# Kernel tuning notes

Measured on AMD Instinct MI355X. Metric: run time of the kernel, lower is better.

The kernel has to match this reference:

```python
"""Hybrid diffusion/flow-matching backbone block over latent tokens with a context prefix.

One trunk layer (DEPTH) in the parallel-branch style (Griffin/Hawk-type merge):
  latent sub-layer 1: h = adaLN(RMSNorm(x)); ONE combined projection h @ w_in whose columns
     feed (a) bidirectional multi-scale retention (RetNet, chunkwise-recurrent form, 2-D axial
     rotary on q/k, per-head RMS group norm, swish output gate), (b) chunked gMLP spatial
     gating (u * (W_s LN(v) + b), W_s a full 128x128 position mixer per channel group), and
     (c) one per-channel sigmoid merge gate per branch; each branch is projected to D_MODEL,
     merged by the gates, then ONE output projection; gated residual add.
  latent sub-layer 2: adaLN(RMSNorm(x)) -> SwiGLU FFN; gated residual add.
  final RMSNorm.
Context tokens share the layer weights, are modulated by c_ctx, and only read context; the
retention latent scans start from the final context states of their own direction.

Inputs: x (BATCH, SEQ, D_MODEL), c (BATCH, D_MODEL), ctx (BATCH, CTX_LEN, D_MODEL),
c_ctx (D_MODEL,), per-layer weights stacked on a leading DEPTH axis.
Output: latent stream (BATCH, SEQ, D_MODEL).
"""
import jax, jax.numpy as jnp
from jax import lax

D_MODEL = 2048
BATCH = 8
SEQ = 2048
DEPTH = 1

CTX_LEN = 256
GRID_W = 64
RET_HEADS = 8
RET_DK = 256
RET_DV = 256
RET_QK = RET_HEADS * RET_DK
RET_VW = RET_HEADS * RET_DV
RET_CHUNK = 128
ROPE_FREQS = RET_DK // 4
ROPE_BASE = 10000.0
SG_GROUPS = 8
SG_CHUNK = 128
SG_WIDTH = 2048
SG_GD = SG_WIDTH // SG_GROUPS
FFN_HIDDEN = -(-8 * D_MODEL // (3 * 256)) * 256
EPS = 1e-6
Q_OFF = 0
K_OFF = Q_OFF + RET_QK
V_OFF = K_OFF + RET_QK
G_OFF = V_OFF + RET_VW
U_OFF = G_OFF + RET_VW
VS_OFF = U_OFF + SG_WIDTH
GR_OFF = VS_OFF + SG_WIDTH
GS_OFF = GR_OFF + D_MODEL
D_IN = GS_OFF + D_MODEL


F32 = jnp.float32


def rmsnorm(x, g):
    xf = x.astype(F32)
    y = xf * lax.rsqrt(jnp.mean(xf * xf, axis=-1, keepdims=True) + EPS)
    return (y * g.astype(F32)).astype(x.dtype)


def layernorm(x, g, b):
    xf = x.astype(F32)
    mu = jnp.mean(xf, axis=-1, keepdims=True)
    var = jnp.mean(jnp.square(xf - mu), axis=-1, keepdims=True)
    y = (xf - mu) * lax.rsqrt(var + EPS)
    return (y * g.astype(F32) + b.astype(F32)).astype(x.dtype)


def adaln(cond, w_mod, b_mod):
    return jnp.split(jax.nn.silu(cond) @ w_mod + b_mod, 6, axis=-1)


def modulate(h, shift, scale):
    return h * (1.0 + scale) + shift


def rope_tables(L):
    rows = L // GRID_W
    row = jnp.repeat(jnp.arange(rows), GRID_W)
    col = jnp.tile(jnp.arange(GRID_W), rows)
    freq = ROPE_BASE ** (-jnp.arange(ROPE_FREQS, dtype=F32) / ROPE_FREQS)
    ang = jnp.stack([row, col], axis=-1).astype(F32)[:, :, None] * freq
    return jnp.cos(ang), jnp.sin(ang)


def apply_rope(x, cos, sin):
    B, L, H, Dk = x.shape
    xb = x.reshape(B, L, H, 2, 2, ROPE_FREQS)
    x1, x2 = xb[..., 0, :], xb[..., 1, :]
    c = cos[None, :, None]
    s = sin[None, :, None]
    return jnp.stack([x1 * c - x2 * s, x2 * c + x1 * s], axis=-2).reshape(B, L, H, Dk).astype(x.dtype)


def log_decay(logit):
    return -jax.nn.softplus(-logit.astype(F32))


def retention_scan(q, k, v, lg, s0, include_diag):
    B, H, L, _ = q.shape
    Dv = v.shape[-1]
    C = RET_CHUNK
    n = L // C

    def chunks(t):
        return jnp.moveaxis(t.reshape(B, H, n, C, t.shape[-1]), 2, 0)

    idx = jnp.arange(C, dtype=F32)
    diff = idx[:, None] - idx[None, :]
    mask = (diff >= 0) if include_diag else (diff > 0)
    decay_in = jnp.where(mask, jnp.exp(lg[:, None, None] * jnp.maximum(diff, 0.0)), 0.0)
    q_dec = jnp.exp(lg[:, None] * (idx + 1.0))[None, :, :, None]
    k_dec = jnp.exp(lg[:, None] * (C - 1.0 - idx))[None, :, :, None]
    c_dec = jnp.exp(lg * C)[None, :, None, None]

    def step(S, qkv):
        qc, kc, vc = qkv
        scores = jnp.einsum('bhid,bhjd->bhij', qc, kc) * decay_in
        out = (jnp.einsum('bhij,bhje->bhie', scores, vc)
               + jnp.einsum('bhid,bhde->bhie', qc, S) * q_dec)
        S = S * c_dec + jnp.einsum('bhjd,bhje->bhde', kc * k_dec, vc)
        return S, out

    _, out = lax.scan(step, s0, (chunks(q), chunks(k), chunks(v)))
    return jnp.moveaxis(out, 0, 2).reshape(B, H, L, Dv)


def bidirectional_retention(q, k, v, lg_f, lg_b, s_f, s_b):
    q, k, v = (jnp.swapaxes(t.astype(F32), 1, 2) for t in (q, k, v))
    flip = lambda t: jnp.flip(t, axis=2)
    fwd = retention_scan(q, k, v, lg_f, s_f, True)
    bwd = flip(retention_scan(flip(q), flip(k), flip(v), lg_b, s_b, False))
    return jnp.swapaxes(fwd + bwd, 1, 2)


def context_states(k, v, lg_f, lg_b):
    Lc = k.shape[2]
    j = jnp.arange(Lc, dtype=F32)
    w_f = jnp.exp(lg_f[:, None] * (Lc - 1.0 - j))[None, :, :, None]
    w_b = jnp.exp(lg_b[:, None] * j)[None, :, :, None]
    s_f = jnp.einsum('bhld,bhle->bhde', k * w_f, v)
    s_b = jnp.einsum('bhld,bhle->bhde', k * w_b, v)
    return s_f, s_b


def spatial_gating(u, vs, ln_g, ln_b, w_s, b_s):
    B, L, _ = u.shape
    n = L // SG_CHUNK
    vn = layernorm(vs, ln_g, ln_b).reshape(B, n, SG_CHUNK, SG_GROUPS, SG_GD)
    mixed = jnp.einsum('gij,bnjgd->bnigd', w_s, vn) + b_s.T[None, None, :, :, None]
    return u * mixed.reshape(B, L, SG_WIDTH)


def token_mixer(h, s_f, s_b, rope, w_in, lg_f, lg_b, sg_ln_g, sg_ln_b, sg_w, sg_b,
                w_ret_o, w_sg_o, w_out):
    B, L, _ = h.shape
    p = h @ w_in
    q = p[..., Q_OFF:K_OFF].reshape(B, L, RET_HEADS, RET_DK)
    k = p[..., K_OFF:V_OFF].reshape(B, L, RET_HEADS, RET_DK) * (RET_DK ** -0.5)
    v = p[..., V_OFF:G_OFF].reshape(B, L, RET_HEADS, RET_DV)
    g_ret = p[..., G_OFF:U_OFF]
    u = jax.nn.gelu(p[..., U_OFF:VS_OFF])
    vs = jax.nn.gelu(p[..., VS_OFF:GR_OFF])
    gate_r = jax.nn.sigmoid(p[..., GR_OFF:GS_OFF].astype(F32))
    gate_s = jax.nn.sigmoid(p[..., GS_OFF:D_IN].astype(F32))
    if rope is not None:
        q = apply_rope(q, *rope)
        k = apply_rope(k, *rope)
    ret = bidirectional_retention(q, k, v, lg_f, lg_b, s_f, s_b)
    ret = ret * lax.rsqrt(jnp.mean(ret * ret, axis=-1, keepdims=True) + EPS)
    ret = ret.reshape(B, L, RET_VW) * jax.nn.silu(g_ret)
    y_ret = ret @ w_ret_o
    y_sg = spatial_gating(u, vs, sg_ln_g, sg_ln_b, sg_w, sg_b) @ w_sg_o
    return (gate_r * y_ret + gate_s * y_sg) @ w_out


def swiglu(h, w_ffn_in, w_ffn_out):
    a, b = jnp.split(h @ w_ffn_in, 2, axis=-1)
    return (jax.nn.silu(a) * b) @ w_ffn_out


def setup_inputs(seed: int = 0) -> dict:
    key = jax.random.key(seed)
    ks = jax.random.split(key, 24)
    nrm = lambda k, shape, s: jax.random.normal(k, shape, F32) * s
    base_logit = jnp.log(2.0 ** (5.0 + jnp.arange(RET_HEADS, dtype=F32)) - 1.0)
    return {
        "x": nrm(ks[0], (BATCH, SEQ, D_MODEL), 1.0),
        "c": nrm(ks[1], (BATCH, D_MODEL), 1.0),
        "ctx": nrm(ks[2], (BATCH, CTX_LEN, D_MODEL), 1.0),
        "c_ctx": nrm(ks[3], (D_MODEL,), 1.0),
        "w_mod": nrm(ks[4], (DEPTH, D_MODEL, 6 * D_MODEL), 0.5 * D_MODEL ** -0.5),
        "b_mod": nrm(ks[5], (DEPTH, 6 * D_MODEL), 0.01),
        "norm1_g": 1.0 + nrm(ks[6], (DEPTH, D_MODEL), 0.02),
        "w_in": nrm(ks[7], (DEPTH, D_MODEL, D_IN), D_MODEL ** -0.5),
        "ret_decay_fwd": base_logit[None] + nrm(ks[8], (DEPTH, RET_HEADS), 0.1),
        "ret_decay_bwd": base_logit[None] + nrm(ks[9], (DEPTH, RET_HEADS), 0.1),
        "sg_ln_g": 1.0 + nrm(ks[10], (DEPTH, SG_WIDTH), 0.02),
        "sg_ln_b": nrm(ks[11], (DEPTH, SG_WIDTH), 0.02),
        "sg_w": nrm(ks[12], (DEPTH, SG_GROUPS, SG_CHUNK, SG_CHUNK), 0.5 * SG_CHUNK ** -0.5),
        "sg_b": 1.0 + nrm(ks[13], (DEPTH, SG_GROUPS, SG_CHUNK), 0.02),
        "w_ret_o": nrm(ks[14], (DEPTH, RET_VW, D_MODEL), RET_VW ** -0.5),
        "w_sg_o": nrm(ks[15], (DEPTH, SG_WIDTH, D_MODEL), SG_WIDTH ** -0.5),
        "w_out": nrm(ks[16], (DEPTH, D_MODEL, D_MODEL), D_MODEL ** -0.5),
        "norm2_g": 1.0 + nrm(ks[17], (DEPTH, D_MODEL), 0.02),
        "w_ffn_in": nrm(ks[18], (DEPTH, D_MODEL, 2 * FFN_HIDDEN), D_MODEL ** -0.5),
        "w_ffn_out": nrm(ks[19], (DEPTH, FFN_HIDDEN, D_MODEL), FFN_HIDDEN ** -0.5),
        "final_norm_g": 1.0 + nrm(ks[20], (D_MODEL,), 0.02),
    }


def reference(x, c, ctx, c_ctx, w_mod, b_mod, norm1_g, w_in, ret_decay_fwd, ret_decay_bwd,
              sg_ln_g, sg_ln_b, sg_w, sg_b, w_ret_o, w_sg_o, w_out, norm2_g,
              w_ffn_in, w_ffn_out, final_norm_g):
    B, L, _ = x.shape
    rope = rope_tables(L)
    ctx_s = ctx
    for l in range(DEPTH):
        sh1, sc1, gt1, sh2, sc2, gt2 = (t[:, None, :] for t in adaln(c, w_mod[l], b_mod[l]))
        csh1, csc1, cgt1, csh2, csc2, cgt2 = adaln(c_ctx, w_mod[l], b_mod[l])
        lg_f = log_decay(ret_decay_fwd[l])
        lg_b = log_decay(ret_decay_bwd[l])
        mixer_params = (w_in[l], lg_f, lg_b, sg_ln_g[l], sg_ln_b[l], sg_w[l], sg_b[l],
                        w_ret_o[l], w_sg_o[l], w_out[l])

        hc = modulate(rmsnorm(ctx_s, norm1_g[l]), csh1, csc1)
        Lc = hc.shape[1]
        kc = (hc @ w_in[l][:, K_OFF:V_OFF]).reshape(B, Lc, RET_HEADS, RET_DK) * (RET_DK ** -0.5)
        vc = (hc @ w_in[l][:, V_OFF:G_OFF]).reshape(B, Lc, RET_HEADS, RET_DV)
        s_f, s_b = context_states(jnp.swapaxes(kc.astype(F32), 1, 2),
                                  jnp.swapaxes(vc.astype(F32), 1, 2), lg_f, lg_b)

        h = modulate(rmsnorm(x, norm1_g[l]), sh1, sc1)
        x = x + gt1 * token_mixer(h, s_f, s_b, rope, *mixer_params)
        h2 = modulate(rmsnorm(x, norm2_g[l]), sh2, sc2)
        x = x + gt2 * swiglu(h2, w_ffn_in[l], w_ffn_out[l])

        if l < DEPTH - 1:
            zero = jnp.zeros((B, RET_HEADS, RET_DK, RET_DV), F32)
            ctx_s = ctx_s + cgt1 * token_mixer(hc, zero, zero, None, *mixer_params)
            hc2 = modulate(rmsnorm(ctx_s, norm2_g[l]), csh2, csc2)
            ctx_s = ctx_s + cgt2 * swiglu(hc2, w_ffn_in[l], w_ffn_out[l])
    return rmsnorm(x, final_norm_g)
```

## Files before the change

### kernel.hip

```cpp
#include <hip/hip_runtime.h>
#include <hip/hip_cooperative_groups.h>
#include <cstdio>
#include <cstdint>
namespace cg = cooperative_groups;

#define LAS __attribute__((address_space(3)))
typedef unsigned short bf16_t;
typedef short bf16x8 __attribute__((ext_vector_type(8)));
typedef short s16x4 __attribute__((ext_vector_type(4)));
typedef short v4i16_t __attribute__((ext_vector_type(4)));
typedef float f32x2 __attribute__((ext_vector_type(2)));
typedef float f32x4 __attribute__((ext_vector_type(4)));
typedef float f32x16 __attribute__((ext_vector_type(16)));
typedef unsigned u32x2 __attribute__((ext_vector_type(2)));
typedef unsigned u32x4 __attribute__((ext_vector_type(4)));
typedef __bf16 bf16x2_t __attribute__((ext_vector_type(2)));

constexpr int DM = 2048, NB = 8, SEQ = 2048, MTOK = NB * SEQ, LCTX = 256, MCTX = NB * LCTX, NH = 8, DIN = 16384, FF = 5632, NMOD = 12288;
constexpr float EPS = 1e-6f;
constexpr size_t MiB = 1u << 20;
constexpr size_t WS_MOD = 0, WS_ROPE = 512 * 1024, WS_SGW = 576 * 1024;
constexpr size_t WS_WF1 = 1 * MiB, WS_WF2 = 45 * MiB, WS_W3 = 67 * MiB, WS_Q = 91 * MiB, WS_WIN = 155 * MiB, WS_H = 219 * MiB, WS_K = 291 * MiB, WS_V = 355 * MiB,
                 WS_KC = 419 * MiB, WS_VC = 427 * MiB, WS_G = 435 * MiB, WS_ST = 499 * MiB, WS_END = 531 * MiB;
constexpr size_t WS_T = WS_WIN, WS_HID = WS_WIN;
constexpr int LDS_BYTES = 153600;
constexpr int LDS_XCH = 131072, LDS_XS = 147456, LDS_STATS = 148480, LDS_BARST = 149504;
constexpr size_t WS_BAR = 896 * 1024;

__device__ __forceinline__ unsigned cvtpk(float lo, float hi) { f32x2 v = {lo, hi}; bf16x2_t b = __builtin_convertvector(v, bf16x2_t); return __builtin_bit_cast(unsigned, b); }
__device__ __forceinline__ float bflo(unsigned w) { return __uint_as_float(w << 16); }
__device__ __forceinline__ float bfhi(unsigned w) { return __uint_as_float(w & 0xffff0000u); }
__device__ __forceinline__ float bf2f(bf16_t b) { return __uint_as_float(((unsigned)b) << 16); }
__device__ __forceinline__ float fast_sigmoid(float x) { return __builtin_amdgcn_rcpf(1.0f + __builtin_amdgcn_exp2f(-1.4426950408889634f * x)); }
__device__ __forceinline__ float fast_silu(float x) { return x * fast_sigmoid(x); }
__device__ __forceinline__ float fast_gelu(float x) { const float z = 0.7978845608028654f * (x + 0.044715f * x * x * x); return x * fast_sigmoid(2.0f * z); }
__device__ __forceinline__ float wave_sum(float v) {
#pragma unroll
    for (int o = 1; o < 64; o <<= 1) v += __shfl_xor(v, o);
    return v;
}

namespace pg8 {
constexpr int BM = 256, BK = 64, HALF = 128, HTB = HALF * BK * 2, STAGE_BYTES = 8 * HTB, NXCD = 8, WGM = 8;
__host__ __device__ __forceinline__ int lds_byte(int r, int c) { const int st = (r >> 4) * 2 + (c >> 5), rr = r & 15, cc = c & 31, ob = rr * 64 + cc * 2; return st * 1024 + (ob ^ (((ob >> 9) & 1) << 5)); }
__host__ __device__ __forceinline__ void stage_rc(int b, int& R, int& C) { const int st = b / 1024, sb = b % 1024, swz = sb ^ (((sb >> 9) & 1) << 5); R = (st >> 1) * 16 + swz / 64; C = (st & 1) * 32 + (swz % 64) / 2; }
__host__ __device__ __forceinline__ int perm32(int rho) { const int n = rho >> 4, i = rho & 15; return 8 * (i >> 2) + 4 * n + (i & 3); }

struct Unit { int pm, pn, which; };
struct Gemm { const bf16_t* A; const bf16_t* Bt; const bf16_t* A2; const bf16_t* Bt2; int K; };

struct Order {
    int nM, nN, pn0, nwg, G, c, nextra, dual;
    __device__ void init(int nM_, int nN_, int pn0_, int nextra_, int G_, int c_, int dual_ = 0) { nM = nM_; nN = nN_; pn0 = pn0_; nwg = nM * nN; nextra = nextra_; G = G_; c = c_; dual = dual_; }
    __device__ bool next(int i, Unit& u) const {
        u.which = dual ? (i & 1) : 0; if (dual) i >>= 1;
        long L = (long)i * G + c;
        if (L < nwg) {
            int wgid = (int)L; { const int q = nwg / NXCD, r = nwg % NXCD, xcd = wgid % NXCD, off = wgid / NXCD; wgid = (xcd < r ? xcd * (q + 1) : r * (q + 1) + (xcd - r) * q) + off; }
            const int nig = WGM * nN, gid = wgid / nig, fm = gid * WGM, gsz = (nM - fm) < WGM ? (nM - fm) : WGM;
            u.pm = fm + ((wgid % nig) % gsz); u.pn = pn0 + (wgid % nig) / gsz; return true;
        }
        L -= nwg;
        if (L < nextra) { u.pm = 64 + (int)(L & 7); u.pn = 8 + (int)(L >> 3); return true; }
        return false;
    }
};

template <class Epi>
__device__ __forceinline__ void gemm_phase(LAS unsigned char* lds, const Gemm g, const Order& S, const Epi& E) {
    int tid_ = threadIdx.x; asm volatile("" : "+v"(tid_));
    const int tid = tid_, wid = __builtin_amdgcn_readfirstlane(tid >> 6), lane = tid & 63, wr = wid >> 2, wc = wid & 3, fr = lane & 15, fq = lane >> 4;
    const int K = g.K, nt = K / BK;
    unsigned voffA[2], voffB[2];
#pragma unroll
    for (int i = 0; i < 2; ++i) { int R, C; stage_rc(tid * 16 + i * 8192, R, C); const int Rb = (R & ~31) + perm32(R & 31);
        voffA[i] = (unsigned)(R * K + C) * 2u; voffB[i] = (unsigned)(Rb * K + C) * 2u; }
    const size_t kstep = (size_t)(BK * 2);
    const size_t hstep = (size_t)HALF * K * 2;
    const size_t tstep = 2 * hstep;
    const unsigned ldsw = (unsigned)wid * 1024u;
    const int aoff = lds_byte(wr * 64 + fr, fq * 8), boff = lds_byte(wc * 32 + fr, fq * 8);
#define PG8_SA(b, h) (((b) * 2 + (h)) * HTB)
#define PG8_SB(b, h) ((4 + (b) * 2 + (h)) * HTB)
#define PG8_STAGE(bufoff, gbase, voff) do { _Pragma("unroll") for (int _i = 0; _i < 2; ++_i) \
        __builtin_amdgcn_global_load_lds((const unsigned*)((const char*)(gbase) + (voff)[_i]), (LAS unsigned*)(lds + (bufoff) + ldsw + _i * 8192), 16, 0, 0); } while (0)
#define PG8_LDA(dst, b, h) do { _Pragma("unroll") for (int m = 0; m < 4; ++m) _Pragma("unroll") for (int k = 0; k < 2; ++k) dst[m][k] = *(const LAS bf16x8*)(lds + PG8_SA(b, h) + aoff + m * 2048 + k * 1024); } while (0)
#define PG8_LDB(dst, b, h) do { _Pragma("unroll") for (int n = 0; n < 2; ++n) _Pragma("unroll") for (int k = 0; k < 2; ++k) dst[n][k] = *(const LAS bf16x8*)(lds + PG8_SB(b, h) + boff + n * 2048 + k * 1024); } while (0)
#define PG8_MMA(ai, bj, At, Bt) do { __builtin_amdgcn_s_setprio(1); _Pragma("unroll") for (int m = 0; m < 4; ++m) _Pragma("unroll") for (int n = 0; n < 2; ++n) _Pragma("unroll") for (int k = 0; k < 2; ++k) \
        acc[ai][bj][m][n] = __builtin_amdgcn_mfma_f32_16x16x32_bf16(Bt[n][k], At[m][k], acc[ai][bj][m][n], 0, 0, 0); __builtin_amdgcn_s_setprio(0); } while (0)
#define PG8_WAIT_V(n) asm volatile("s_waitcnt vmcnt(" #n ")" ::: "memory")
#define PG8_WAIT_L(n) asm volatile("s_waitcnt lgkmcnt(" #n ")" ::: "memory")
#define PG8_BAR __builtin_amdgcn_s_barrier()
#define PG8_SCHED __builtin_amdgcn_sched_barrier(0)
    Unit cur, nxt; int ui = 0;
    if (!S.next(0, cur)) return;
    f32x4 acc[2][2][4][2];
#pragma unroll
    for (int a = 0; a < 2; ++a)
#pragma unroll
        for (int b = 0; b < 2; ++b)
#pragma unroll
            for (int m = 0; m < 4; ++m)
#pragma unroll
                for (int n = 0; n < 2; ++n) acc[a][b][m][n] = (f32x4){0.f, 0.f, 0.f, 0.f};
    bf16x8 At[4][2], B0[2][2], B1[2][2];
    const char* cA = (const char*)(cur.which ? g.A2 : g.A) + (size_t)cur.pm * tstep; const char* cB = (const char*)(cur.which ? g.Bt2 : g.Bt) + (size_t)cur.pn * tstep;
// ... 348 lines not shown
    if (kt < c.kend) ret_issue<true>(lds + 32768 + (kt & 1) * 65536, c.Vl0 + (size_t)(kt * 64) * DM, wid, lane);
    const LAS unsigned char* Kl = lds + (kt & 1) * 65536;
    int krow = 32 * c.hf + c.r; asm volatile("" : "+v"(krow));
    const LAS unsigned char* kb = Kl + krow * 512; const int cx = ((krow & 15) ^ c.h) << 4;
    f32x16 st;
#pragma unroll
    for (int i = 0; i < 16; ++i) st[i] = 0.f;
    bf16x8 kf[2][4];
#define RET_PIN asm volatile("" ::: "memory")
#define RET_SB __builtin_amdgcn_sched_barrier(0)
#define RET_KREAD(g) do { _Pragma("unroll") for (int j = 0; j < 4; ++j) kf[(g) & 1][j] = *(const LAS bf16x8*)(kb + ((32 * (4 * (g) + j)) ^ cx)); RET_PIN; } while (0)
#define RET_KMMA(g) do { _Pragma("unroll") for (int j = 0; j < 4; ++j) st = MFMA32(kf[(g) & 1][j], qf[4 * (g) + j], st); } while (0)
    RET_KREAD(0); RET_SB;
    RET_KREAD(1); RET_KMMA(0); RET_SB;
    RET_KREAD(2); RET_KMMA(1); RET_SB;
    RET_KREAD(3); RET_KMMA(2); RET_SB;
    if (PV) {
        const LAS unsigned char* Vl = lds + 32768 + ((kt + 1) & 1) * 65536;
        int vb = c.vlane; asm volatile("" : "+v"(vb));
        const LAS unsigned char* vbase = Vl + vb;
        const LAS unsigned char* pbase = xch + c.pbx;
        const int vo0 = ((0 ^ c.tq) & 3) << 6, vo1 = ((1 ^ c.tq) & 3) << 6, vo2 = ((2 ^ c.tq) & 3) << 6, vo3 = ((3 ^ c.tq) & 3) << 6;
        s16x4 vlo[2][4], vhi[2][4]; bf16x8 pf[2];
#define RET_VREAD(g) do { const LAS unsigned char* _p = vbase + ((g) * 16) * 512; pf[(g) & 1] = *(const LAS bf16x8*)(pbase + (g) * 1024); \
            vlo[(g) & 1][0] = vtr(_p + vo0); vhi[(g) & 1][0] = vtr(_p + vo0 + 4096); vlo[(g) & 1][1] = vtr(_p + vo1); vhi[(g) & 1][1] = vtr(_p + vo1 + 4096); \
            vlo[(g) & 1][2] = vtr(_p + vo2); vhi[(g) & 1][2] = vtr(_p + vo2 + 4096); vlo[(g) & 1][3] = vtr(_p + vo3); vhi[(g) & 1][3] = vtr(_p + vo3 + 4096); RET_PIN; } while (0)
#define RET_VMMA(g) do { _Pragma("unroll") for (int d = 0; d < 4; ++d) O[d] = MFMA32(pf[(g) & 1], __builtin_shufflevector(vlo[(g) & 1][d], vhi[(g) & 1][d], 0, 1, 2, 3, 4, 5, 6, 7), O[d]); } while (0)
        RET_VREAD(0); RET_KMMA(3); RET_SB;
        RET_VREAD(1); RET_VMMA(0); RET_SB;
        RET_VREAD(2); RET_VMMA(1); RET_SB;
        RET_VREAD(3); RET_VMMA(2); RET_SB;
        RET_VMMA(3); RET_SB;
#undef RET_VREAD
#undef RET_VMMA
    } else {
        RET_KMMA(3); RET_SB;
    }
#undef RET_KREAD
#undef RET_KMMA
#undef RET_SB
#undef RET_PIN
    {
        const int k0 = kt * 64 + 32 * c.hf;
        if (!CTX) {
            const int d0 = c.iabs - (k0 + 4 * c.h);
            if (k0 != c.qr0) {
                const bool fwd = c.qr0 > k0;
                const float m = fwd ? c.gi : c.gb, m8 = fwd ? c.gi8 : c.gb8;
                float w[4]; w[0] = __builtin_amdgcn_exp2f((float)d0 * (fwd ? c.lf2 : -c.lb2)); w[1] = w[0] * m; w[2] = w[1] * m; w[3] = w[2] * m;
#pragma unroll
                for (int q4 = 0; q4 < 4; ++q4) {
#pragma unroll
                    for (int e = 0; e < 4; ++e) { st[4 * q4 + e] *= w[e]; w[e] *= m8; } }
            } else {
#pragma unroll
                for (int i = 0; i < 16; ++i) { const int dist = d0 - ((i & 3) + 8 * (i >> 2)); const float fd = (float)dist; st[i] *= __builtin_amdgcn_exp2f(fd * (dist >= 0 ? c.lf2 : -c.lb2)); }
            }
        } else {
            const int l0 = (kt - 32) * 64 + 32 * c.hf + 4 * c.h;
            float wf[4], wb[4];
            wf[0] = __builtin_amdgcn_exp2f(c.lf2 * (float)(c.iabs + LCTX - l0)); wf[1] = wf[0] * c.gi; wf[2] = wf[1] * c.gi; wf[3] = wf[2] * c.gi;
            wb[0] = __builtin_amdgcn_exp2f(c.lb2 * (float)(SEQ + l0 - c.iabs)); wb[1] = wb[0] * c.gb; wb[2] = wb[1] * c.gb; wb[3] = wb[2] * c.gb;
#pragma unroll
            for (int q4 = 0; q4 < 4; ++q4) {
#pragma unroll
                for (int e = 0; e < 4; ++e) { st[4 * q4 + e] *= wf[e] + wb[e]; wf[e] *= c.gi8; wb[e] *= c.gb8; } }
        }
    }
    u32x4 p0, p1;
    p0.x = cvtpk(st[0], st[1]); p0.y = cvtpk(st[2], st[3]); p0.z = cvtpk(st[4], st[5]); p0.w = cvtpk(st[6], st[7]);
    p1.x = cvtpk(st[8], st[9]); p1.y = cvtpk(st[10], st[11]); p1.z = cvtpk(st[12], st[13]); p1.w = cvtpk(st[14], st[15]);
    asm volatile("s_waitcnt lgkmcnt(0)" ::: "memory");
    __builtin_amdgcn_s_barrier();
    asm volatile("" ::: "memory");
    *(LAS u32x4*)(xch + c.myx) = p0; *(LAS u32x4*)(xch + c.myx + 1024) = p1;
}

__device__ __forceinline__ void retention_unit(LAS unsigned char* lds, const Args& a, int b, int hh, int qb, int wid, int lane) {
    unsigned char* ws = a.ws;
    bf16_t* Qp = (bf16_t*)(ws + WS_Q); const bf16_t* Kp = (const bf16_t*)(ws + WS_K); const bf16_t* Vp = (const bf16_t*)(ws + WS_V);
    const bf16_t* Gp = (const bf16_t*)(ws + WS_G);
    asm volatile("" : "+v"(lane));
    const int r = lane & 31, h = lane >> 5, rg = wid >> 1, hf = wid & 1;
    const int ch = qb >> 3, kbeg = 16 * ch;
    RetC c; c.kend = kbeg + 16;
    c.lf2 = -log1pf(expf(-a.dec_f[hh])) * 1.4426950408889634f; c.lb2 = -log1pf(expf(-a.dec_b[hh])) * 1.4426950408889634f;
    c.iabs = qb * 128 + rg * 32 + r; c.qr0 = qb * 128 + rg * 32; c.r = r; c.h = h; c.hf = hf;
    c.gi = exp2f(-c.lf2); { const float t2 = c.gi * c.gi, t4 = t2 * t2; c.gi8 = t4 * t4; } c.gb = exp2f(c.lb2); { const float t2 = c.gb * c.gb, t4 = t2 * t2; c.gb8 = t4 * t4; }
#define RET_UNI(x) x = __uint_as_float(__builtin_amdgcn_readfirstlane(__float_as_uint(x)))
    RET_UNI(c.lf2); RET_UNI(c.lb2); RET_UNI(c.gi); RET_UNI(c.gi8); RET_UNI(c.gb); RET_UNI(c.gb8);
#undef RET_UNI
    bf16x8 qf[16];
    { const bf16_t* qp = Qp + (size_t)(b * SEQ + c.iabs) * DM + hh * 256 + 8 * h;
#pragma unroll
      for (int s = 0; s < 16; ++s) qf[s] = *(const bf16x8*)(qp + 16 * s); }
    f32x16 O[4];
#pragma unroll
    for (int d = 0; d < 4; ++d)
#pragma unroll
        for (int i = 0; i < 16; ++i) O[d][i] = 0.f;
    c.Kl0 = Kp + (size_t)(b * SEQ) * DM + hh * 256; c.Vl0 = Vp + (size_t)(b * SEQ) * DM + hh * 256;
    const int tq = (lane & 15) >> 2, tp = lane & 3, g16 = (lane >> 4) & 1;
    c.tq = tq; c.vlane = (4 * h + tq) * 512 + (2 * g16 + (tp >> 1)) * 16 + (tp & 1) * 8 + hf * 256;
    c.myx = ((wid * 2) * 64 + lane) * 16; c.pbx = (((wid & ~1) * 2) * 64 + lane) * 16;
    ret_issue<false>(lds, c.Kl0 + (size_t)(kbeg * 64) * DM, wid, lane);
    ret_iter<false, false>(lds, c, kbeg, O, qf, wid, lane);
#pragma unroll 1
    for (int kt = kbeg + 1; kt <= kbeg + 16; ++kt) ret_iter<true, false>(lds, c, kt, O, qf, wid, lane);
    {
        const bf16_t* ST = (const bf16_t*)(ws + WS_ST) + (size_t)((b * 8 + hh) * 4) * 65536;
        const int g16 = (lane >> 4) & 1, tp = lane & 3, tq = c.tq;
        const unsigned l0 = (unsigned)(__UINTPTR_TYPE__)lds;
#pragma unroll 1
        for (int dir = 0; dir < 2; ++dir) {
            __syncthreads();
            const bf16_t* S = ST + (size_t)(dir * 2 + ch) * 65536;
            { const int row0 = 32 * wid + (lane >> 5), pc = lane & 31;
              const bf16_t* sp = S + (size_t)row0 * 256; unsigned ld = l0 + wid * 16384;
#pragma unroll 1
              for (int cc = 0; cc < 16; ++cc) { const int lc = pc ^ (((2 * cc + (lane >> 5)) & 3) << 2);
                  glds16(sp + lc * 8, (unsigned)__builtin_amdgcn_readfirstlane(ld)); sp += 512; ld += 1024; } }
            asm volatile("s_waitcnt vmcnt(0)" ::: "memory");
            __syncthreads();
            const float aq = __builtin_amdgcn_exp2f(dir == 0 ? c.lf2 * (float)(c.iabs - 1024 * ch + 1) : c.lb2 * (float)(1024 * (ch + 1) - c.iabs));
#pragma unroll
            for (int s = 0; s < 16; ++s) {
                const u32x4 qw = __builtin_bit_cast(u32x4, qf[s]); u32x4 pw;
                pw.x = cvtpk(bflo(qw.x) * aq, bfhi(qw.x) * aq); pw.y = cvtpk(bflo(qw.y) * aq, bfhi(qw.y) * aq);
                pw.z = cvtpk(bflo(qw.z) * aq, bfhi(qw.z) * aq); pw.w = cvtpk(bflo(qw.w) * aq, bfhi(qw.w) * aq);
                const bf16x8 af = __builtin_bit_cast(bf16x8, pw);
                const LAS unsigned char* vb = lds + (16 * s + 8 * h + tq) * 512 + (2 * g16 + (tp >> 1)) * 16 + (tp & 1) * 8;
#pragma unroll
                for (int d = 0; d < 4; ++d) { const int blk = 4 * hf + d;
                    const LAS unsigned char* vp = vb + (((blk ^ tq) & 3) << 6) + (blk >> 2) * 256;
                    const s16x4 lo = vtr(vp), hi = vtr(vp + 4 * 512);
                    O[d] = MFMA32(af, __builtin_shufflevector(lo, hi, 0, 1, 2, 3, 4, 5, 6, 7), O[d]); }
            }
        }
    }
    LAS float* xs = (LAS float*)(lds + LDS_XS);
    float rs[16];
#pragma unroll
    for (int i = 0; i < 16; ++i) { float s = 0.f;
#pragma unroll
        for (int d = 0; d < 4; ++d) s += O[d][i] * O[d][i];
        s += __shfl_xor(s, 1); s += __shfl_xor(s, 2); s += __shfl_xor(s, 4); s += __shfl_xor(s, 8); s += __shfl_xor(s, 16);
        rs[i] = s; if (r == 0) xs[wid * 32 + (i & 3) + 8 * (i >> 2) + 4 * h] = s; }
    __syncthreads();
#pragma unroll
    for (int i = 0; i < 16; ++i) { const float s = rs[i] + xs[(wid ^ 1) * 32 + (i & 3) + 8 * (i >> 2) + 4 * h]; rs[i] = 1.0f / sqrtf(s * (1.0f / 256.0f) + EPS); }
    const size_t obase = (size_t)(b * SEQ + qb * 128 + rg * 32 + 4 * h) * DM + hh * 256 + hf * 128 + r;
#pragma unroll
    for (int hh2 = 0; hh2 < 2; ++hh2) {
        bf16_t gv[8][4];
#pragma unroll
        for (int ii = 0; ii < 8; ++ii) { const int i = hh2 * 8 + ii; const size_t off = obase + (size_t)((i & 3) + 8 * (i >> 2)) * DM;
#pragma unroll
            for (int d = 0; d < 4; ++d) gv[ii][d] = Gp[off + 32 * d]; }
        asm volatile("" ::: "memory");
#pragma unroll
        for (int ii = 0; ii < 8; ++ii) { const int i = hh2 * 8 + ii; const size_t off = obase + (size_t)((i & 3) + 8 * (i >> 2)) * DM;
#pragma unroll
            for (int d = 0; d < 4; ++d) Qp[off + 32 * d] = (bf16_t)(cvtpk(O[d][i] * rs[i] * bf2f(gv[ii][d]), 0.f) & 0xffffu); }
        asm volatile("" ::: "memory");
    }
}

__device__ __forceinline__ void state_unit(LAS unsigned char* lds, const Args& a, int b, int hh, int dir, int eh, int wid, int lane) {
    unsigned char* ws = a.ws;
    asm volatile("" : "+v"(lane));
    const int r = lane & 31, h = lane >> 5, tq = (lane & 15) >> 2, tp = lane & 3, g16 = (lane >> 4) & 1;
    float lg2 = -log1pf(expf(-(dir ? a.dec_b[hh] : a.dec_f[hh]))) * 1.4426950408889634f;
    lg2 = __uint_as_float(__builtin_amdgcn_readfirstlane(__float_as_uint(lg2)));
    const float m = exp2f(dir ? lg2 : -lg2);
    const float g1024 = exp2f(1024.0f * lg2);
    const bf16_t* Kc = (const bf16_t*)(ws + WS_KC) + (size_t)(b * LCTX) * DM + hh * 256; const bf16_t* Vc = (const bf16_t*)(ws + WS_VC) + (size_t)(b * LCTX) * DM + hh * 256;
    const bf16_t* Kl = (const bf16_t*)(ws + WS_K) + (size_t)(b * SEQ + dir * 1024) * DM + hh * 256; const bf16_t* Vl = (const bf16_t*)(ws + WS_V) + (size_t)(b * SEQ + dir * 1024) * DM + hh * 256;
    bf16_t* ST = (bf16_t*)(ws + WS_ST) + (size_t)((b * 8 + hh) * 4) * 65536;
    f32x16 acc[4];
#pragma unroll
    for (int d = 0; d < 4; ++d)
#pragma unroll
        for (int i = 0; i < 16; ++i) acc[d][i] = 0.f;
    const int lanec = (2 * g16 + (tp >> 1)) * 16 + (tp & 1) * 8;
    ret_issue<true>(lds, Kc, wid, lane); ret_issue<true>(lds + 32768, Vc, wid, lane);
#pragma unroll 1
    for (int t = 0; t < 20; ++t) {
        asm volatile("s_waitcnt vmcnt(0) lgkmcnt(0)" ::: "memory");
        __builtin_amdgcn_s_barrier();
        asm volatile("" ::: "memory");
        if (t + 1 < 20) { const int t1 = t + 1; const bf16_t* kp = t1 < 4 ? Kc + (size_t)(t1 * 64) * DM : Kl + (size_t)((t1 - 4) * 64) * DM; const bf16_t* vp = t1 < 4 ? Vc + (size_t)(t1 * 64) * DM : Vl + (size_t)((t1 - 4) * 64) * DM;
            ret_issue<true>(lds + (t1 & 1) * 65536, kp, wid, lane); ret_issue<true>(lds + (t1 & 1) * 65536 + 32768, vp, wid, lane); }
        if (t == 4) {
            bf16_t* S = ST + (size_t)(dir ? 3 : 0) * 65536;
#pragma unroll
            for (int d = 0; d < 4; ++d)
#pragma unroll
                for (int i = 0; i < 16; ++i) { S[(size_t)(32 * wid + (i & 3) + 8 * (i >> 2) + 4 * h) * 256 + 128 * eh + 32 * d + r] = (bf16_t)(cvtpk(acc[d][i], 0.f) & 0xffffu); acc[d][i] *= g1024; }
        }
        const LAS unsigned char* Kt = lds + (t & 1) * 65536; const LAS unsigned char* Vt = Kt + 32768;
        const int p0 = (t < 4 ? 64 * t : 64 * (t - 4)) + 8 * h, last = t < 4 ? 255 : 1023;
#pragma unroll
        for (int s = 0; s < 4; ++s) {
            const LAS unsigned char* kb = Kt + (16 * s + 8 * h + tq) * 512 + lanec + (((wid ^ tq) & 3) << 6) + (wid >> 2) * 256;
            const s16x4 klo = vtr(kb), khi = vtr(kb + 4 * 512);
            const int p = p0 + 16 * s;
            float w = __builtin_amdgcn_exp2f(lg2 * (float)(dir ? p : last - p));
            const u32x2 lw = __builtin_bit_cast(u32x2, klo), hw = __builtin_bit_cast(u32x2, khi);
            float kv[8] = {bflo(lw.x), bfhi(lw.x), bflo(lw.y), bfhi(lw.y), bflo(hw.x), bfhi(hw.x), bflo(hw.y), bfhi(hw.y)};
#pragma unroll
            for (int j = 0; j < 8; ++j) { kv[j] *= w; w *= m; }
            u32x4 pw; pw.x = cvtpk(kv[0], kv[1]); pw.y = cvtpk(kv[2], kv[3]); pw.z = cvtpk(kv[4], kv[5]); pw.w = cvtpk(kv[6], kv[7]);
            const bf16x8 af = __builtin_bit_cast(bf16x8, pw);
            const LAS unsigned char* vb = Vt + (16 * s + 8 * h + tq) * 512 + lanec;
#pragma unroll
            for (int d = 0; d < 4; ++d) { const int blk = 4 * eh + d;
                const LAS unsigned char* vp = vb + (((blk ^ tq) & 3) << 6) + (blk >> 2) * 256;
                const s16x4 lo = vtr(vp), hi = vtr(vp + 4 * 512);
                acc[d] = MFMA32(af, __builtin_shufflevector(lo, hi, 0, 1, 2, 3, 4, 5, 6, 7), acc[d]); }
        }
    }
    { bf16_t* S = ST + (size_t)(dir ? 2 : 1) * 65536;
#pragma unroll
      for (int d = 0; d < 4; ++d)
#pragma unroll
          for (int i = 0; i < 16; ++i) S[(size_t)(32 * wid + (i & 3) + 8 * (i >> 2) + 4 * h) * 256 + 128 * eh + 32 * d + r] = (bf16_t)(cvtpk(acc[d][i], 0.f) & 0xffffu); }
}

__device__ __forceinline__ void spatial_unit(LAS unsigned char* lds, const Args& a, int b, int n, int ghalf, int tid, int wid, int lane) {
    bf16_t* Up = (bf16_t*)a.out; const bf16_t* VSp = (const bf16_t*)a.out + (size_t)MTOK * DM;
    const bf16_t* Wb = (const bf16_t*)(a.ws + WS_SGW);
    asm volatile("" : "+v"(lane)); asm volatile("" : "+v"(tid));
    LAS f32x2* stats = (LAS f32x2*)(lds + LDS_STATS);
    const int tok0 = b * SEQ + n * 128;
#pragma unroll 1
    for (int t0 = wid * 16; t0 < wid * 16 + 16; t0 += 4) {
        u32x4 w[4][4];
#pragma unroll
        for (int tt = 0; tt < 4; ++tt)
#pragma unroll
            for (int j = 0; j < 4; ++j) w[tt][j] = *(const u32x4*)(VSp + (size_t)(tok0 + t0 + tt) * DM + j * 512 + lane * 8);
#pragma unroll
        for (int tt = 0; tt < 4; ++tt) { float s = 0.f, ss = 0.f;
#pragma unroll
            for (int j = 0; j < 4; ++j)
#pragma unroll
                for (int e = 0; e < 4; ++e) { const float x0 = bflo(w[tt][j][e]), x1 = bfhi(w[tt][j][e]); s += x0 + x1; ss += x0 * x0 + x1 * x1; }
            s = wave_sum(s); ss = wave_sum(ss);
            const float mean = s * (1.0f / DM); float var = ss * (1.0f / DM) - mean * mean; var = var > 0.f ? var : 0.f;
            if (lane == 0) stats[t0 + tt] = (f32x2){mean, 1.0f / sqrtf(var + EPS)}; }
    }
    __syncthreads();
    const int r = lane & 31, h = lane >> 5, ib = wid & 3, dbh = wid >> 2;
    const int tq = (lane & 15) >> 2, tp = lane & 3, g16 = (lane >> 4) & 1;
    for (int gi = 0; gi < 4; ++gi) {
        const int g = ghalf * 4 + gi;
        { const int lc = tid & 31, ch = g * 256 + lc * 8, row0 = tid >> 5;
          u32x4 w[8];
#pragma unroll
          for (int it = 0; it < 8; ++it) w[it] = *(const u32x4*)(VSp + (size_t)(tok0 + row0 + it * 16) * DM + ch);
          const f32x4 g0 = *(const f32x4*)(a.sg_ln_g + ch), g1 = *(const f32x4*)(a.sg_ln_g + ch + 4), b0 = *(const f32x4*)(a.sg_ln_b + ch), b1 = *(const f32x4*)(a.sg_ln_b + ch + 4);
#pragma unroll
          for (int it = 0; it < 8; ++it) { const int row = row0 + it * 16; const f32x2 st = stats[row];
            u32x4 o;
            o.x = cvtpk((bflo(w[it].x) - st.x) * st.y * g0[0] + b0[0], (bfhi(w[it].x) - st.x) * st.y * g0[1] + b0[1]);
            o.y = cvtpk((bflo(w[it].y) - st.x) * st.y * g0[2] + b0[2], (bfhi(w[it].y) - st.x) * st.y * g0[3] + b0[3]);
            o.z = cvtpk((bflo(w[it].z) - st.x) * st.y * g1[0] + b1[0], (bfhi(w[it].z) - st.x) * st.y * g1[1] + b1[1]);
            o.w = cvtpk((bflo(w[it].w) - st.x) * st.y * g1[2] + b1[2], (bfhi(w[it].w) - st.x) * st.y * g1[3] + b1[3]);
            *(LAS u32x4*)(lds + row * 512 + ((lc ^ ((row & 3) << 2)) << 4)) = o; } }
        __syncthreads();
        f32x16 acc[4];
#pragma unroll
        for (int d = 0; d < 4; ++d)
#pragma unroll
            for (int i = 0; i < 16; ++i) acc[d][i] = 0.f;
        const bf16_t* wrow = Wb + (size_t)g * 16384 + (size_t)(ib * 32 + r) * 128 + 8 * h;
        bf16x8 afr[8];
#pragma unroll
        for (int ks = 0; ks < 8; ++ks) afr[ks] = *(const bf16x8*)(wrow + 16 * ks);
#pragma unroll
        for (int ks = 0; ks < 8; ++ks) {
            const bf16x8 af = afr[ks];
            const LAS unsigned char* vb = lds + (16 * ks + 8 * h + tq) * 512 + (2 * g16 + (tp >> 1)) * 16 + (tp & 1) * 8;
#pragma unroll
            for (int d = 0; d < 4; ++d) { const int db = dbh * 4 + d;
                const LAS unsigned char* vp = vb + (((db ^ tq) & 3) << 6) + (db >> 2) * 256;
                const s16x4 lo = vtr(vp), hi = vtr(vp + 4 * 512);
                const bf16x8 bfr = __builtin_shufflevector(lo, hi, 0, 1, 2, 3, 4, 5, 6, 7);
                acc[d] = MFMA32(af, bfr, acc[d]); }
        }
#pragma unroll
        for (int hh2 = 0; hh2 < 2; ++hh2) {
            bf16_t uv[8][4]; float bias[8];
#pragma unroll
            for (int ii = 0; ii < 8; ++ii) { const int i = hh2 * 8 + ii, il = ib * 32 + (i & 3) + 8 * (i >> 2) + 4 * h; bias[ii] = a.sg_b[g * 128 + il];
                const size_t off = (size_t)(tok0 + il) * DM + g * 256 + dbh * 128 + r;
#pragma unroll
                for (int d = 0; d < 4; ++d) uv[ii][d] = Up[off + 32 * d]; }
            asm volatile("" ::: "memory");
#pragma unroll
            for (int ii = 0; ii < 8; ++ii) { const int i = hh2 * 8 + ii, il = ib * 32 + (i & 3) + 8 * (i >> 2) + 4 * h;
                const size_t off = (size_t)(tok0 + il) * DM + g * 256 + dbh * 128 + r;
#pragma unroll
                for (int d = 0; d < 4; ++d) Up[off + 32 * d] = (bf16_t)(cvtpk(bf2f(uv[ii][d]) * (acc[d][i] + bias[ii]), 0.f) & 0xffffu); }
            asm volatile("" ::: "memory");
        }
        __syncthreads();
    }
}
// ... 7 lines not shown
#define XCD_BAR_WORDS 3456
#define XB_SPIN_CAP (1u << 22)
__device__ __forceinline__ unsigned xb_ld(unsigned* p)              { return __hip_atomic_load(p, __ATOMIC_RELAXED, __HIP_MEMORY_SCOPE_AGENT); }
__device__ __forceinline__ unsigned xb_add(unsigned* p, unsigned v) { return __hip_atomic_fetch_add(p, v, __ATOMIC_RELAXED, __HIP_MEMORY_SCOPE_AGENT); }
__device__ __forceinline__ unsigned xb_xcc_id() { return (unsigned)__builtin_amdgcn_s_getreg((3 << 11) | 20) & 0xFu; }
#define XB_SPIN(cond, bar) do { unsigned _sp = 0; while (cond) { __builtin_amdgcn_s_sleep(1); \
    if ((++_sp & 255u) == 0u) { if (xb_ld(&(bar)[XB_TMO])) break; if (_sp > XB_SPIN_CAP) { atomicAdd(&(bar)[XB_TMO], 1u); break; } } } } while (0)
struct XcdBarrier { unsigned* bar; unsigned x; volatile LAS unsigned* st; };
__device__ __forceinline__ XcdBarrier xcd_barrier_post(unsigned* bar, volatile LAS unsigned* st) {
    XcdBarrier b; b.bar = bar; b.x = xb_xcc_id(); b.st = st;
    if (threadIdx.x == 0) (void)xb_add(&bar[XB_XCNT(b.x)], 1u);
    return b;
}
__device__ __forceinline__ void xcd_barrier_complete(unsigned* bar, unsigned x, unsigned& nloc, unsigned& nx) {
    const unsigned G = gridDim.x * gridDim.y * gridDim.z;
    unsigned sum, cnt, mine, sp = 0u;
    for (;;) {
        sum = 0u; cnt = 0u; mine = 0u;
#pragma unroll
        for (unsigned j = 0; j < 16; ++j) { const unsigned c = xb_ld(&bar[XB_XCNT(j)]); sum += c; cnt += (c > 0u) ? 1u : 0u; mine = (j == x) ? c : mine; }
        if (sum == G) break;
        __builtin_amdgcn_s_sleep(1);
        if ((++sp & 255u) == 0u) { if (xb_ld(&bar[XB_TMO])) break; if (sp > XB_SPIN_CAP) { atomicAdd(&bar[XB_TMO], 1u); break; } }
    }
    nloc = mine > 0u ? mine : 1u; nx = cnt > 0u ? cnt : 1u;
}
__device__ __forceinline__ void xcd_barrier(const XcdBarrier& b) {
    asm volatile("s_waitcnt vmcnt(0)" ::: "memory");
    __syncthreads();
    if (threadIdx.x == 0) {
        unsigned* bar = b.bar;
        __builtin_amdgcn_s_waitcnt(0);
        unsigned nloc = b.st[0], nx = b.st[1];
        if (nloc == 0u) { xcd_barrier_complete(bar, b.x, nloc, nx); b.st[0] = nloc; b.st[1] = nx; }
        const unsigned old = xb_add(&bar[XB_XSUB(b.x)], 1u);
        const unsigned gen = old / nloc;
        if (old + 1u == (gen + 1u) * nloc) {
            __builtin_amdgcn_fence(__ATOMIC_RELEASE, "agent");
            asm volatile("s_waitcnt vmcnt(0)" ::: "memory");
            const unsigned og = xb_add(&bar[XB_TOP], 1u);
            const unsigned tg = og / nx;
            if (og + 1u == (tg + 1u) * nx) xb_add(&bar[XB_TOPGEN], 1u);
            else XB_SPIN(xb_ld(&bar[XB_TOPGEN]) == tg, bar);
            __builtin_amdgcn_fence(__ATOMIC_ACQUIRE, "agent");
            xb_add(&bar[XB_XGEN(b.x)], 1u);
            asm volatile("s_waitcnt vmcnt(0)" ::: "memory");
        } else {
            XB_SPIN(xb_ld(&bar[XB_XGEN(b.x)]) == gen, bar);
            __builtin_amdgcn_fence(__ATOMIC_ACQUIRE, "agent");
            asm volatile("s_waitcnt vmcnt(0)" ::: "memory");
        }
    }
    __syncthreads();
}

__global__ void __launch_bounds__(512, 2) fwd_megakernel(Args a) {
    extern __shared__ __attribute__((aligned(16))) unsigned char lds_raw[];
    LAS unsigned char* lds = (LAS unsigned char*)lds_raw;
    cg::grid_group grid = cg::this_grid();
    const int tid = threadIdx.x, wid = __builtin_amdgcn_readfirstlane(tid >> 6), lane = tid & 63;
    const int G = gridDim.x, bx = blockIdx.x;
    unsigned char* ws = a.ws;
    const float* MOD = (const float*)(ws + WS_MOD);
    const int gw = bx * 8 + wid, NGW = G * 8;

    if (tid < 4) ((LAS unsigned*)(lds + LDS_BARST))[tid] = 0u;
    __syncthreads();
    const XcdBarrier xbar = xcd_barrier_post((unsigned*)(ws + WS_BAR), (volatile LAS unsigned*)(lds + LDS_BARST));
#define GRID_BAR() xcd_barrier(xbar)
    if (a.dec_f[0] < -1e30f) grid.sync();
    p0_prologue(a, lds, tid, wid, lane, G);
    GRID_BAR();
    rows_phase<false>(a.x, a.ctx, MTOK, MTOK + MCTX, a.norm1_g, MOD, 0, DM, (void*)(ws + WS_H), gw, NGW, lane);
    GRID_BAR();
    {
        EpiIn E{(bf16_t*)(ws + WS_Q), (bf16_t*)(ws + WS_K), (bf16_t*)(ws + WS_V), (bf16_t*)(ws + WS_G), (bf16_t*)a.out, (bf16_t*)a.out + (size_t)MTOK * DM,
                (bf16_t*)(ws + WS_KC), (bf16_t*)(ws + WS_VC), (const f32x4*)(ws + WS_ROPE)};
        pg8::Gemm g{(const bf16_t*)(ws + WS_H), (const bf16_t*)(ws + WS_WIN), nullptr, nullptr, DM}; pg8::Order S; S.init(64, 48, 0, 128, G, bx);
        pg8::gemm_phase(lds, g, S, E);
        if (G == 256) { if (bx >= 128) convert_ffn(a, lds, (bx - 128) * 8 + wid, 128 * 8, wid, lane); }
        else convert_ffn(a, lds, gw, NGW, wid, lane);
    }
    GRID_BAR();
    for (int idx = bx; idx < 256; idx += G) { state_unit(lds, a, idx >> 5, (idx >> 2) & 7, (idx >> 1) & 1, idx & 1, wid, lane); __syncthreads(); }
    for (int idx = bx; idx < 256; idx += G) { spatial_unit(lds, a, idx >> 5, (idx >> 1) & 15, idx & 1, tid, wid, lane); }
    GRID_BAR();
    for (int i = 0; ; ++i) {
        int b, hh, qb;
        if (G == 256) { if (i >= 4) break; const int xcd = bx & 7, j = i * 32 + (bx >> 3); hh = xcd; b = j >> 4; qb = j & 15; }
        else { const int idx = i * G + bx; if (idx >= 1024) break; b = idx >> 7; hh = (idx >> 4) & 7; qb = idx & 15; }
        retention_unit(lds, a, b, hh, qb, wid, lane);
        __syncthreads();
    }
    GRID_BAR();
    {
        EpiIn E{(bf16_t*)(ws + WS_Q), (bf16_t*)(ws + WS_K), (bf16_t*)(ws + WS_V), (bf16_t*)(ws + WS_G), (bf16_t*)a.out, (bf16_t*)a.out + (size_t)MTOK * DM,
                (bf16_t*)(ws + WS_KC), (bf16_t*)(ws + WS_VC), (const f32x4*)(ws + WS_ROPE)};
        pg8::Gemm g{(const bf16_t*)(ws + WS_H), (const bf16_t*)(ws + WS_WIN), nullptr, nullptr, DM}; pg8::Order S; S.init(64, 16, 48, 0, G, bx);
        pg8::gemm_phase(lds, g, S, E);
    }
    GRID_BAR();
    {
        EpiDual E{(const bf16_t*)(ws + WS_K), (const bf16_t*)(ws + WS_V), (bf16_t*)(ws + WS_G)};
        pg8::Gemm g{(const bf16_t*)(ws + WS_Q), (const bf16_t*)(ws + WS_W3), (const bf16_t*)a.out, (const bf16_t*)(ws + WS_W3 + 8 * MiB), DM}; pg8::Order S; S.init(64, 8, 0, 0, G, bx, 1);
        pg8::gemm_phase(lds, g, S, E);
    }
    GRID_BAR();
    {
        EpiRes E{a.x, MOD + 2 * DM, a.out};
        pg8::Gemm g{(const bf16_t*)(ws + WS_G), (const bf16_t*)(ws + WS_W3 + 16 * MiB), nullptr, nullptr, DM}; pg8::Order S; S.init(64, 8, 0, 0, G, bx);
        pg8::gemm_phase(lds, g, S, E);
    }
    GRID_BAR();
    rows_phase<false>(a.out, a.out, MTOK, MTOK, a.norm2_g, MOD, 3 * DM, 4 * DM, (void*)(ws + WS_Q), gw, NGW, lane);
    GRID_BAR();
    {
        EpiSwiglu E{(bf16_t*)(ws + WS_HID)};
        pg8::Gemm g{(const bf16_t*)(ws + WS_Q), (const bf16_t*)(ws + WS_WF1), nullptr, nullptr, DM}; pg8::Order S; S.init(64, 44, 0, 0, G, bx);
        pg8::gemm_phase(lds, g, S, E);
    }
    GRID_BAR();
    {
        EpiRes E{a.out, MOD + 5 * DM, a.out};
        pg8::Gemm g{(const bf16_t*)(ws + WS_HID), (const bf16_t*)(ws + WS_WF2), nullptr, nullptr, FF}; pg8::Order S; S.init(64, 8, 0, 0, G, bx);
        pg8::gemm_phase(lds, g, S, E);
    }
    GRID_BAR();
    rows_phase<true>(a.out, a.out, MTOK, MTOK, a.final_g, MOD, 0, 0, (void*)a.out, gw, NGW, lane);
}

extern "C" void kernel_launch(void* const* d_in, const int* in_sizes, int n_in, void* d_out, int out_size, void* d_ws, size_t ws_size, hipStream_t stream) {
    static int grid_blocks = 0;
    if (grid_blocks == 0) {
        if (n_in != 21 || out_size != MTOK * DM || ws_size < WS_END) { fprintf(stderr, "kernel_launch: unexpected problem (n_in %d, out %d, ws %zu)\n", n_in, out_size, ws_size); grid_blocks = -1; return; }
        int dev = 0, cus = 0, per_cu = 0;
        hipGetDevice(&dev);
        hipDeviceGetAttribute(&cus, hipDeviceAttributeMultiprocessorCount, dev);
        if (hipFuncSetAttribute((const void*)fwd_megakernel, hipFuncAttributeMaxDynamicSharedMemorySize, LDS_BYTES) != hipSuccess) { fprintf(stderr, "kernel_launch: hipFuncSetAttribute failed\n"); grid_blocks = -1; return; }
        if (hipOccupancyMaxActiveBlocksPerMultiprocessor(&per_cu, (const void*)fwd_megakernel, 512, LDS_BYTES) != hipSuccess || per_cu < 1) { fprintf(stderr, "kernel_launch: occupancy query gave %d\n", per_cu); per_cu = 1; }
        (void)hipGetLastError();
        grid_blocks = cus * (per_cu > 1 ? 1 : per_cu);
        if (grid_blocks < 1) grid_blocks = 256;
    }
    if (grid_blocks < 0) return;
    if (hipMemsetAsync((char*)d_ws + WS_BAR, 0, XCD_BAR_WORDS * 4, stream) != hipSuccess) { fprintf(stderr, "kernel_launch: memset of the barrier words failed\n"); return; }
    Args a{};
    const float** pp = (const float**)&a;
    for (int i = 0; i < 21; ++i) pp[i] = (const float*)d_in[i];
    a.out = (float*)d_out; a.ws = (unsigned char*)d_ws;
    void* args[] = {&a};
    hipError_t e = hipLaunchCooperativeKernel((const void*)fwd_megakernel, dim3(grid_blocks), dim3(512), args, LDS_BYTES, stream);
    if (e != hipSuccess) fprintf(stderr, "cooperative launch failed: %s (grid %d)\n", hipGetErrorString(e), grid_blocks);
}
```

Measured before the change: 2.903 ms.

## Shrink retention chunk size to 512 for boundary states in output buffer

Changes the chunkwise retention split from 1024-token to 512-token chunks. Each query block now does intra-chunk attention over 8 key tiles instead of 16, and reads its cross-chunk contribution from a precomputed boundary state. The state pass writes four boundary states per direction, stored in the spare half of the output buffer rather than a dedicated workspace region. Because that buffer previously held the spatial-gating VS input, the spatial phase is moved before the state phase and gets an extra grid barrier. The intent is to cut the quadratic intra-chunk matmul work, at the cost of a longer sequential state scan, more state traffic and an added barrier.

```diff
diff --git a/kernel.hip b/kernel.hip
--- a/kernel.hip
+++ b/kernel.hip
@@ -21,7 +21,8 @@
 constexpr size_t MiB = 1u << 20;
 constexpr size_t WS_MOD = 0, WS_ROPE = 512 * 1024, WS_SGW = 576 * 1024;
 constexpr size_t WS_WF1 = 1 * MiB, WS_WF2 = 45 * MiB, WS_W3 = 67 * MiB, WS_Q = 91 * MiB, WS_WIN = 155 * MiB, WS_H = 219 * MiB, WS_K = 291 * MiB, WS_V = 355 * MiB,
-                 WS_KC = 419 * MiB, WS_VC = 427 * MiB, WS_G = 435 * MiB, WS_ST = 499 * MiB, WS_END = 531 * MiB;
+                 WS_KC = 419 * MiB, WS_VC = 427 * MiB, WS_G = 435 * MiB, WS_END = 499 * MiB;
+constexpr int RCH = 512, NRCH = SEQ / RCH;
 constexpr size_t WS_T = WS_WIN, WS_HID = WS_WIN;
 constexpr int LDS_BYTES = 153600;
 constexpr int LDS_XCH = 131072, LDS_XS = 147456, LDS_STATS = 148480, LDS_BARST = 149504;
@@ -536,8 +537,8 @@
     const bf16_t* Gp = (const bf16_t*)(ws + WS_G);
     asm volatile("" : "+v"(lane));
     const int r = lane & 31, h = lane >> 5, rg = wid >> 1, hf = wid & 1;
-    const int ch = qb >> 3, kbeg = 16 * ch;
-    RetC c; c.kend = kbeg + 16;
+    const int ch = qb / (RCH / 128), kbeg = (RCH / 64) * ch;
+    RetC c; c.kend = kbeg + RCH / 64;
     c.lf2 = -log1pf(expf(-a.dec_f[hh])) * 1.4426950408889634f; c.lb2 = -log1pf(expf(-a.dec_b[hh])) * 1.4426950408889634f;
     c.iabs = qb * 128 + rg * 32 + r; c.qr0 = qb * 128 + rg * 32; c.r = r; c.h = h; c.hf = hf;
     c.gi = exp2f(-c.lf2); { const float t2 = c.gi * c.gi, t4 = t2 * t2; c.gi8 = t4 * t4; } c.gb = exp2f(c.lb2); { const float t2 = c.gb * c.gb, t4 = t2 * t2; c.gb8 = t4 * t4; }
@@ -560,15 +561,15 @@
     ret_issue<false>(lds, c.Kl0 + (size_t)(kbeg * 64) * DM, wid, lane);
     ret_iter<false, false>(lds, c, kbeg, O, qf, wid, lane);
 #pragma unroll 1
-    for (int kt = kbeg + 1; kt <= kbeg + 16; ++kt) ret_iter<true, false>(lds, c, kt, O, qf, wid, lane);
+    for (int kt = kbeg + 1; kt <= kbeg + RCH / 64; ++kt) ret_iter<true, false>(lds, c, kt, O, qf, wid, lane);
     {
-        const bf16_t* ST = (const bf16_t*)(ws + WS_ST) + (size_t)((b * 8 + hh) * 4) * 65536;
+        const bf16_t* ST = (const bf16_t*)a.out + (size_t)MTOK * DM + (size_t)((b * 8 + hh) * 2 * NRCH) * 65536;
         const int g16 = (lane >> 4) & 1, tp = lane & 3, tq = c.tq;
         const unsigned l0 = (unsigned)(__UINTPTR_TYPE__)lds;
 #pragma unroll 1
         for (int dir = 0; dir < 2; ++dir) {
             __syncthreads();
-            const bf16_t* S = ST + (size_t)(dir * 2 + ch) * 65536;
+            const bf16_t* S = ST + (size_t)(dir * NRCH + ch) * 65536;
             { const int row0 = 32 * wid + (lane >> 5), pc = lane & 31;
               const bf16_t* sp = S + (size_t)row0 * 256; unsigned ld = l0 + wid * 16384;
 #pragma unroll 1
@@ -576,7 +577,7 @@
                   glds16(sp + lc * 8, (unsigned)__builtin_amdgcn_readfirstlane(ld)); sp += 512; ld += 1024; } }
             asm volatile("s_waitcnt vmcnt(0)" ::: "memory");
             __syncthreads();
-            const float aq = __builtin_amdgcn_exp2f(dir == 0 ? c.lf2 * (float)(c.iabs - 1024 * ch + 1) : c.lb2 * (float)(1024 * (ch + 1) - c.iabs));
+            const float aq = __builtin_amdgcn_exp2f(dir == 0 ? c.lf2 * (float)(c.iabs - RCH * ch + 1) : c.lb2 * (float)(RCH * (ch + 1) - c.iabs));
 #pragma unroll
             for (int s = 0; s < 16; ++s) {
                 const u32x4 qw = __builtin_bit_cast(u32x4, qf[s]); u32x4 pw;
@@ -627,10 +628,12 @@
     float lg2 = -log1pf(expf(-(dir ? a.dec_b[hh] : a.dec_f[hh]))) * 1.4426950408889634f;
     lg2 = __uint_as_float(__builtin_amdgcn_readfirstlane(__float_as_uint(lg2)));
     const float m = exp2f(dir ? lg2 : -lg2);
-    const float g1024 = exp2f(1024.0f * lg2);
+    const float gch = exp2f((float)RCH * lg2);
     const bf16_t* Kc = (const bf16_t*)(ws + WS_KC) + (size_t)(b * LCTX) * DM + hh * 256; const bf16_t* Vc = (const bf16_t*)(ws + WS_VC) + (size_t)(b * LCTX) * DM + hh * 256;
-    const bf16_t* Kl = (const bf16_t*)(ws + WS_K) + (size_t)(b * SEQ + dir * 1024) * DM + hh * 256; const bf16_t* Vl = (const bf16_t*)(ws + WS_V) + (size_t)(b * SEQ + dir * 1024) * DM + hh * 256;
-    bf16_t* ST = (bf16_t*)(ws + WS_ST) + (size_t)((b * 8 + hh) * 4) * 65536;
+    const bf16_t* Kl = (const bf16_t*)(ws + WS_K) + (size_t)(b * SEQ) * DM + hh * 256; const bf16_t* Vl = (const bf16_t*)(ws + WS_V) + (size_t)(b * SEQ) * DM + hh * 256;
+    bf16_t* ST = (bf16_t*)a.out + (size_t)MTOK * DM + (size_t)((b * 8 + hh) * 2 * NRCH) * 65536;
+    constexpr int TPC = RCH / 64, NT = 4 + (NRCH - 1) * TPC;
+#define ST_ROW(t_) ((t_) < 4 ? 0 : (dir ? (NRCH - 1 - ((t_) - 4) / TPC) : ((t_) - 4) / TPC) * RCH + (((t_) - 4) % TPC) * 64)
     f32x16 acc[4];
 #pragma unroll
     for (int d = 0; d < 4; ++d)
@@ -639,21 +642,21 @@
     const int lanec = (2 * g16 + (tp >> 1)) * 16 + (tp & 1) * 8;
     ret_issue<true>(lds, Kc, wid, lane); ret_issue<true>(lds + 32768, Vc, wid, lane);
 #pragma unroll 1
-    for (int t = 0; t < 20; ++t) {
+    for (int t = 0; t < NT; ++t) {
         asm volatile("s_waitcnt vmcnt(0) lgkmcnt(0)" ::: "memory");
         __builtin_amdgcn_s_barrier();
         asm volatile("" ::: "memory");
-        if (t + 1 < 20) { const int t1 = t + 1; const bf16_t* kp = t1 < 4 ? Kc + (size_t)(t1 * 64) * DM : Kl + (size_t)((t1 - 4) * 64) * DM; const bf16_t* vp = t1 < 4 ? Vc + (size_t)(t1 * 64) * DM : Vl + (size_t)((t1 - 4) * 64) * DM;
+        if (t + 1 < NT) { const int t1 = t + 1; const bf16_t* kp = t1 < 4 ? Kc + (size_t)(t1 * 64) * DM : Kl + (size_t)ST_ROW(t1) * DM; const bf16_t* vp = t1 < 4 ? Vc + (size_t)(t1 * 64) * DM : Vl + (size_t)ST_ROW(t1) * DM;
             ret_issue<true>(lds + (t1 & 1) * 65536, kp, wid, lane); ret_issue<true>(lds + (t1 & 1) * 65536 + 32768, vp, wid, lane); }
-        if (t == 4) {
-            bf16_t* S = ST + (size_t)(dir ? 3 : 0) * 65536;
+        if (t >= 4 && (t - 4) % TPC == 0) {
+            const int wi = (t - 4) / TPC; bf16_t* S = ST + (size_t)(dir ? NRCH + (NRCH - 1 - wi) : wi) * 65536;
 #pragma unroll
             for (int d = 0; d < 4; ++d)
 #pragma unroll
-                for (int i = 0; i < 16; ++i) { S[(size_t)(32 * wid + (i & 3) + 8 * (i >> 2) + 4 * h) * 256 + 128 * eh + 32 * d + r] = (bf16_t)(cvtpk(acc[d][i], 0.f) & 0xffffu); acc[d][i] *= g1024; }
+                for (int i = 0; i < 16; ++i) { S[(size_t)(32 * wid + (i & 3) + 8 * (i >> 2) + 4 * h) * 256 + 128 * eh + 32 * d + r] = (bf16_t)(cvtpk(acc[d][i], 0.f) & 0xffffu); acc[d][i] *= gch; }
         }
         const LAS unsigned char* Kt = lds + (t & 1) * 65536; const LAS unsigned char* Vt = Kt + 32768;
-        const int p0 = (t < 4 ? 64 * t : 64 * (t - 4)) + 8 * h, last = t < 4 ? 255 : 1023;
+        const int p0 = (t < 4 ? 64 * t : 64 * ((t - 4) % TPC)) + 8 * h, last = t < 4 ? 255 : RCH - 1;
 #pragma unroll
         for (int s = 0; s < 4; ++s) {
             const LAS unsigned char* kb = Kt + (16 * s + 8 * h + tq) * 512 + lanec + (((wid ^ tq) & 3) << 6) + (wid >> 2) * 256;
@@ -674,11 +677,12 @@
                 acc[d] = MFMA32(af, __builtin_shufflevector(lo, hi, 0, 1, 2, 3, 4, 5, 6, 7), acc[d]); }
         }
     }
-    { bf16_t* S = ST + (size_t)(dir ? 2 : 1) * 65536;
+    { bf16_t* S = ST + (size_t)(dir ? NRCH : NRCH - 1) * 65536;
 #pragma unroll
       for (int d = 0; d < 4; ++d)
 #pragma unroll
           for (int i = 0; i < 16; ++i) S[(size_t)(32 * wid + (i & 3) + 8 * (i >> 2) + 4 * h) * 256 + 128 * eh + 32 * d + r] = (bf16_t)(cvtpk(acc[d][i], 0.f) & 0xffffu); }
+#undef ST_ROW
 }
 
 __device__ __forceinline__ void spatial_unit(LAS unsigned char* lds, const Args& a, int b, int n, int ghalf, int tid, int wid, int lane) {
@@ -852,8 +856,9 @@
         else convert_ffn(a, lds, gw, NGW, wid, lane);
     }
     GRID_BAR();
+    for (int idx = bx; idx < 256; idx += G) { spatial_unit(lds, a, idx >> 5, (idx >> 1) & 15, idx & 1, tid, wid, lane); }
+    GRID_BAR();
     for (int idx = bx; idx < 256; idx += G) { state_unit(lds, a, idx >> 5, (idx >> 2) & 7, (idx >> 1) & 1, idx & 1, wid, lane); __syncthreads(); }
-    for (int idx = bx; idx < 256; idx += G) { spatial_unit(lds, a, idx >> 5, (idx >> 1) & 15, idx & 1, tid, wid, lane); }
     GRID_BAR();
     for (int i = 0; ; ++i) {
         int b, hh, qb;
```

Measured after the change: 2.870 ms. About the same (-1.1%).
